# Kernel optimization log

Measured on AMD Instinct MI355X. Metric: run time of the kernel, lower is better.

The kernel has to match this reference:

```python
"""Hybrid decoder block: macaron SwiGLU pair around three parallel token mixers
(chunkwise retention, differential attention, memory cross-attention) merged by
per-channel sigmoid gates (Griffin-style), then one output projection.

Inputs:
  x         (BATCH, SEQ, D_MODEL) float32   residual stream
  mem       (BATCH, MEM_LEN, D_MODEL) float32 fixed memory tokens
  positions (BATCH, SEQ) int32              absolute positions (contiguous per row)
  per-layer parameters stacked along a leading DEPTH axis
Output:
  (BATCH, SEQ, D_MODEL)
"""
import math
import jax, jax.numpy as jnp
from jax import lax
import numpy as np

D_MODEL = 1024
BATCH = 8
SEQ = 2048
DEPTH = 1

MEM_LEN = 256
RET_HEADS = 4
RET_DK = 256
RET_DV = 512
RET_CHUNK = 128
ROPE_BASE = 10000.0
DIFF_HEADS = 8
DIFF_D = 64
Q_BLOCK = 128
MEM_HEADS = 4
MEM_D = 256
D_FF = 2816
FFN_RES = 0.5
EPS = 1e-6
NEG = -1e30
N_BRANCH = 3

RET_QK_W = RET_HEADS * RET_DK
RET_V_W = RET_HEADS * RET_DV
DIFF_QK_W = DIFF_HEADS * 2 * DIFF_D
DIFF_V_W = DIFF_HEADS * 2 * DIFF_D
MEM_Q_W = MEM_HEADS * MEM_D
IN_SPLITS = (RET_QK_W, RET_QK_W, RET_V_W, RET_V_W, DIFF_QK_W, DIFF_QK_W, DIFF_V_W, MEM_Q_W, N_BRANCH * D_MODEL)
IN_WIDTH = sum(IN_SPLITS)


def rms_norm(x, g=None):
    xf = x.astype(jnp.float32)
    y = xf * lax.rsqrt(jnp.mean(xf * xf, axis=-1, keepdims=True) + EPS)
    if g is not None:
        y = y * g.astype(jnp.float32)
    return y.astype(x.dtype)


def swiglu_ffn(h, w_in, w_out):
    gate, up = jnp.split(h @ w_in, 2, axis=-1)
    return (jax.nn.silu(gate) * up) @ w_out


def rotary(x, positions):
    half = x.shape[-1] // 2
    inv = ROPE_BASE ** (-jnp.arange(half, dtype=jnp.float32) / half)
    ang = positions.astype(jnp.float32)[..., None] * inv
    cos = jnp.cos(ang)[:, :, None, :]
    sin = jnp.sin(ang)[:, :, None, :]
    x1, x2 = x[..., :half], x[..., half:]
    return jnp.concatenate([x1 * cos - x2 * sin, x1 * sin + x2 * cos], axis=-1)


def retention(q, k, v, positions):
    """Chunkwise-recurrent multi-scale retention. q,k (B,S,H,dk), v (B,S,H,dv) -> (B,S,H,dv) f32."""
    B, S, H, dk = q.shape
    dv = v.shape[-1]
    C = RET_CHUNK
    n = S // C
    q = rotary(q.astype(jnp.float32), positions)
    k = rotary(k.astype(jnp.float32), positions) * (dk ** -0.5)
    v = v.astype(jnp.float32)

    def chunks(t):
        return t.reshape(B, n, C, H, t.shape[-1]).transpose(1, 0, 3, 2, 4)

    log_g = jnp.log1p(-(2.0 ** (-5.0 - jnp.arange(H, dtype=jnp.float32))))
    idx = jnp.arange(C, dtype=jnp.float32)
    dist = idx[:, None] - idx[None, :]
    intra_decay = jnp.where(dist >= 0, jnp.exp(log_g[:, None, None] * jnp.maximum(dist, 0.0)), 0.0)
    q_decay = jnp.exp(log_g[:, None] * (idx + 1.0))[:, :, None]
    k_decay = jnp.exp(log_g[:, None] * (C - 1.0 - idx))[:, :, None]
    chunk_decay = jnp.exp(log_g * C)[:, None, None]

    def step(state, qkv):
        qc, kc, vc = qkv
        scores = jnp.einsum('bhid,bhjd->bhij', qc, kc) * intra_decay
        out = (jnp.einsum('bhij,bhje->bhie', scores, vc)
               + jnp.einsum('bhid,bhde->bhie', qc * q_decay, state))
        state = chunk_decay * state + jnp.einsum('bhjd,bhje->bhde', kc * k_decay, vc)
        return state, out

    state0 = jnp.zeros((B, H, dk, dv), jnp.float32)
    _, out = lax.scan(step, state0, (chunks(q), chunks(k), chunks(v)))
    return out.transpose(1, 0, 3, 2, 4).reshape(B, S, H, dv)


def diff_attention(q, k, v, lam):
    """Causal differential attention, NoPE, swept over 128-query blocks.
    q,k (B,S,H,2,d) (already QK-normed), v (B,S,H,2d) -> (B,S,H,2d)."""
    B, S, H, _, d = q.shape
    nb = S // Q_BLOCK
    kh = k.transpose(0, 2, 3, 1, 4)
    vh = v.transpose(0, 2, 1, 3)
    qb = q.transpose(0, 2, 3, 1, 4).reshape(B, H, 2, nb, Q_BLOCK, d).transpose(3, 0, 1, 2, 4, 5)
    starts = jnp.arange(nb) * Q_BLOCK
    kpos = jnp.arange(S)
    scale = d ** -0.5

    def block(args):
        qblk, start = args
        s = jnp.einsum('bhcqd,bhckd->bhcqk', qblk, kh).astype(jnp.float32) * scale
        qpos = start + jnp.arange(Q_BLOCK)
        s = jnp.where(kpos[None, :] <= qpos[:, None], s, NEG)
        p = jax.nn.softmax(s, axis=-1)
        a = p[:, :, 0] - lam * p[:, :, 1]
        return jnp.einsum('bhqk,bhke->bhqe', a.astype(vh.dtype), vh)

    out = lax.map(block, (qb, starts))
    return out.transpose(1, 0, 3, 2, 4).reshape(B, S, H, 2 * d)


def memory_attention(q, k, v):
    """Cross-attention into memory tokens. q (B,S,H,d), k,v (B,M,H,d) -> (B,S,H,d)."""
    s = jnp.einsum('bshd,bmhd->bhsm', q, k).astype(jnp.float32) * (q.shape[-1] ** -0.5)
    p = jax.nn.softmax(s, axis=-1)
    return jnp.einsum('bhsm,bmhd->bshd', p.astype(v.dtype), v)


def setup_inputs(seed: int = 0) -> dict:
    key = jax.random.key(seed)
    ks = jax.random.split(key, 32)
    f32 = jnp.float32

    def normal(k, shape, scale):
        return jax.random.normal(k, shape, f32) * scale

    def gain(k, shape):
        return 1.0 + 0.02 * jax.random.normal(k, shape, f32)

    L = DEPTH
    start = jax.random.randint(ks[2], (BATCH, 1), 0, 1024)
    positions = (start + jnp.arange(SEQ)[None, :]).astype(jnp.int32)
    return {
        "x": normal(ks[0], (BATCH, SEQ, D_MODEL), 1.0),
        "mem": normal(ks[1], (BATCH, MEM_LEN, D_MODEL), 1.0),
        "positions": positions,
        "g_ffn1": gain(ks[3], (L, D_MODEL)),
        "w_ffn1_in": normal(ks[4], (L, D_MODEL, 2 * D_FF), D_MODEL ** -0.5),
        "w_ffn1_out": normal(ks[5], (L, D_FF, D_MODEL), D_FF ** -0.5),
        "g_mix": gain(ks[6], (L, D_MODEL)),
        "w_in": normal(ks[7], (L, D_MODEL, IN_WIDTH), D_MODEL ** -0.5),
        "g_diff_q": gain(ks[8], (L, DIFF_D)),
        "g_diff_k": gain(ks[9], (L, DIFF_D)),
        "lam_q1": normal(ks[10], (L, DIFF_D), 0.1),
        "lam_k1": normal(ks[11], (L, DIFF_D), 0.1),
        "lam_q2": normal(ks[12], (L, DIFF_D), 0.1),
        "lam_k2": normal(ks[13], (L, DIFF_D), 0.1),
        "g_diff_out": gain(ks[14], (L, 2 * DIFF_D)),
        "g_mem_q": gain(ks[15], (L, MEM_D)),
        "g_mem_k": gain(ks[16], (L, MEM_D)),
        "g_mem": gain(ks[17], (L, D_MODEL)),
        "w_mem_kv": normal(ks[18], (L, D_MODEL, 2 * MEM_Q_W), D_MODEL ** -0.5),
        "w_br_ret": normal(ks[19], (L, RET_V_W, D_MODEL), RET_V_W ** -0.5),
        "w_br_diff": normal(ks[20], (L, DIFF_V_W, D_MODEL), DIFF_V_W ** -0.5),
        "w_br_mem": normal(ks[21], (L, MEM_Q_W, D_MODEL), MEM_Q_W ** -0.5),
        "w_o": normal(ks[22], (L, D_MODEL, D_MODEL), D_MODEL ** -0.5),
        "g_ffn2": gain(ks[23], (L, D_MODEL)),
        "w_ffn2_in": normal(ks[24], (L, D_MODEL, 2 * D_FF), D_MODEL ** -0.5),
        "w_ffn2_out": normal(ks[25], (L, D_FF, D_MODEL), D_FF ** -0.5),
    }


def reference(x, mem, positions, g_ffn1, w_ffn1_in, w_ffn1_out, g_mix, w_in,
              g_diff_q, g_diff_k, lam_q1, lam_k1, lam_q2, lam_k2, g_diff_out,
              g_mem_q, g_mem_k, g_mem, w_mem_kv, w_br_ret, w_br_diff, w_br_mem,
              w_o, g_ffn2, w_ffn2_in, w_ffn2_out):
    B, S, _ = x.shape
    M = mem.shape[1]
    offsets = np.cumsum(IN_SPLITS)[:-1].tolist()
    for l in range(DEPTH):
        lam_init = 0.8 - 0.6 * math.exp(-0.3 * l)

        x = x + FFN_RES * swiglu_ffn(rms_norm(x, g_ffn1[l]), w_ffn1_in[l], w_ffn1_out[l])

        h = rms_norm(x, g_mix[l])
        rq, rk, rv, rg, dq, dk, dv, mq, gates = jnp.split(h @ w_in[l], offsets, axis=-1)

        ret = retention(rq.reshape(B, S, RET_HEADS, RET_DK), rk.reshape(B, S, RET_HEADS, RET_DK),
                        rv.reshape(B, S, RET_HEADS, RET_DV), positions)
        ret = rms_norm(ret) * jax.nn.silu(rg.reshape(B, S, RET_HEADS, RET_DV).astype(jnp.float32))
        ret = ret.reshape(B, S, RET_V_W).astype(x.dtype)

        lam = (jnp.exp(jnp.sum(lam_q1[l].astype(jnp.float32) * lam_k1[l].astype(jnp.float32)))
               - jnp.exp(jnp.sum(lam_q2[l].astype(jnp.float32) * lam_k2[l].astype(jnp.float32)))
               + lam_init)
        dqn = rms_norm(dq.reshape(B, S, DIFF_HEADS, 2, DIFF_D), g_diff_q[l])
        dkn = rms_norm(dk.reshape(B, S, DIFF_HEADS, 2, DIFF_D), g_diff_k[l])
        dif = diff_attention(dqn, dkn, dv.reshape(B, S, DIFF_HEADS, 2 * DIFF_D), lam)
        dif = (rms_norm(dif, g_diff_out[l]) * (1.0 - lam_init)).reshape(B, S, DIFF_V_W)

        mk, mv = jnp.split(rms_norm(mem, g_mem[l]) @ w_mem_kv[l], 2, axis=-1)
        mo = memory_attention(rms_norm(mq.reshape(B, S, MEM_HEADS, MEM_D), g_mem_q[l]),
                              rms_norm(mk.reshape(B, M, MEM_HEADS, MEM_D), g_mem_k[l]),
                              mv.reshape(B, M, MEM_HEADS, MEM_D)).reshape(B, S, MEM_Q_W)

        gt = jax.nn.sigmoid(gates.reshape(B, S, N_BRANCH, D_MODEL))
        y = (gt[:, :, 0] * (ret @ w_br_ret[l])
             + gt[:, :, 1] * (dif @ w_br_diff[l])
             + gt[:, :, 2] * (mo @ w_br_mem[l]))
        x = x + y @ w_o[l]

        x = x + FFN_RES * swiglu_ffn(rms_norm(x, g_ffn2[l]), w_ffn2_in[l], w_ffn2_out[l])
    return x
```

## Files before the change

### kernel.hip

```cpp
#include <hip/hip_runtime.h>
#include <cstdio>
#include <cstdint>

#define LAS __attribute__((address_space(3)))
#define GAS __attribute__((address_space(1)))
typedef unsigned short bf16_t;
typedef short bf16x8 __attribute__((ext_vector_type(8)));
typedef float f32x4 __attribute__((ext_vector_type(4)));
typedef float f32x2 __attribute__((ext_vector_type(2)));
typedef unsigned u32x4 __attribute__((ext_vector_type(4)));
typedef unsigned u32x2 __attribute__((ext_vector_type(2)));

constexpr int NB = 8, SEQ = 2048, DM = 1024, TOK = NB * SEQ, MEML = 256, DFF = 2816;
constexpr int NMIX = 8192;
constexpr float EPS = 1e-6f;
constexpr float LOG2E = 1.4426950408889634f;
constexpr float C2Q = 0.125f * LOG2E;
constexpr float LAM_INIT = 0.2f;

constexpr size_t MiB = 1u << 20;
constexpr size_t WS_CTL = 0, CTL_ZERO_BYTES = 1 * MiB;
constexpr size_t WS_SSQ1 = 1 * MiB, WS_SSQ2 = 2 * MiB;
constexpr size_t WS_MKN = 3 * MiB, WS_MVT = 7 * MiB;
constexpr size_t WS_WMIX = 11 * MiB;
constexpr size_t WS_XB = 27 * MiB;
constexpr size_t WS_RET = 59 * MiB;
constexpr size_t WS_DIF = 123 * MiB;
constexpr size_t WS_MO = 155 * MiB;
constexpr size_t WS_Q = 187 * MiB, WS_K = 191 * MiB, WS_KTS = 195 * MiB, WS_VT = 199 * MiB, WS_DQ = 207 * MiB, WS_DK = 211 * MiB,
                 WS_DV = 215 * MiB, WS_MQ = 219 * MiB, WS_O0 = 223 * MiB, WS_O1 = 227 * MiB, WS_S = 231 * MiB;
constexpr size_t WS_ROT = 247 * MiB;
constexpr size_t WS_WRG = 249 * MiB;
constexpr size_t WS_ACT = 59 * MiB;
constexpr size_t WS_WF1I = 147 * MiB, WS_WF1O = 158 * MiB;
constexpr size_t WS_MEMN = 164 * MiB, WS_MKVRAW = 168 * MiB, WS_WMKV = 176 * MiB;
constexpr size_t WS_WGATE = 11 * MiB, WS_WBRR = 17 * MiB, WS_WBRD = 21 * MiB, WS_WBRM = 23 * MiB, WS_WO = 25 * MiB;
constexpr size_t WS_Y = 187 * MiB, WS_STASH = 219 * MiB;
constexpr size_t WS_WF2I = 59 * MiB, WS_WF2O = 70 * MiB, WS_ACT2 = 76 * MiB;
constexpr size_t WS_END = 256 * MiB;

constexpr int CW_BAR = 4096;

constexpr int RING_BYTES = 131072, LDSCTL_OFF = RING_BYTES, MISC_OFF = LDSCTL_OFF + 320, LDS_BYTES = 147456;
constexpr int NWAVES = 8;

__device__ __forceinline__ unsigned cvt_pk_bf16(float lo, float hi) { unsigned r; asm volatile("v_cvt_pk_bf16_f32 %0, %1, %2" : "=v"(r) : "v"(lo), "v"(hi)); return r; }
__device__ __forceinline__ u32x2 pack4(f32x4 v) { u32x2 w; w.x = cvt_pk_bf16(v[0], v[1]); w.y = cvt_pk_bf16(v[2], v[3]); return w; }
__device__ __forceinline__ unsigned short bf16_1(float v) { return (unsigned short)(cvt_pk_bf16(v, 0.f) & 0xffffu); }
__device__ __forceinline__ float bf2f(unsigned short b) { return __uint_as_float(((unsigned)b) << 16); }
__device__ __forceinline__ float siluf(float x) { return x * __builtin_amdgcn_rcpf(1.0f + __builtin_amdgcn_exp2f(-x * LOG2E)); }
__device__ __forceinline__ float sigmf(float x) { return __builtin_amdgcn_rcpf(1.0f + __builtin_amdgcn_exp2f(-x * LOG2E)); }
__device__ __forceinline__ float row_rs(const float* ssq, int row) {
    const f32x4 a = *(const f32x4*)(ssq + (size_t)row * 4);
    return __builtin_amdgcn_rsqf(((a[0] + a[1]) + (a[2] + a[3])) * (1.0f / 1024.0f) + EPS);
}
__device__ __forceinline__ int opaque_tid() { int t = threadIdx.x; asm volatile("" : "+v"(t)); return t; }
__device__ __forceinline__ f32x4 mfma16(bf16x8 a, bf16x8 b, f32x4 c) { return __builtin_amdgcn_mfma_f32_16x16x32_bf16(a, b, c, 0, 0, 0); }

namespace pg8 {
constexpr int BM = 256, BK = 64, HALF = 128, HTB = HALF * BK * 2, STAGE_BYTES = 8 * HTB, NXCD = 8, WGM = 8;
__host__ __device__ __forceinline__ int lds_byte(int r, int c) { const int st = (r >> 4) * 2 + (c >> 5), rr = r & 15, cc = c & 31, ob = rr * 64 + cc * 2; return st * 1024 + (ob ^ (((ob >> 9) & 1) << 5)); }
__host__ __device__ __forceinline__ void stage_rc(int b, int& R, int& C) { const int st = b / 1024, sb = b % 1024, swz = sb ^ (((sb >> 9) & 1) << 5); R = (st >> 1) * 16 + swz / 64; C = (st & 1) * 32 + (swz % 64) / 2; }
struct Unit { int pm, pn, ui; };
struct Gemm { const bf16_t* A; const bf16_t* Bt; int M, N, K; };
struct StaticOrder {
    int nM, nN, nwg, G, c;
    __host__ __device__ void init(int M, int N, int G_, int c_) { nM = M / BM; nN = N / BM; nwg = nM * nN; G = G_; c = c_; }
    __host__ __device__ bool next(int i, Unit& u) const {
        const long L = (long)i * G + c; if (L >= nwg) return false;
        int wgid = (int)L; { const int q = nwg / NXCD, r = nwg % NXCD, xcd = wgid % NXCD, off = wgid / NXCD; wgid = (xcd < r ? xcd * (q + 1) : r * (q + 1) + (xcd - r) * q) + off; }
        const int nig = WGM * nN, gid = wgid / nig, fm = gid * WGM, gsz = (nM - fm) < WGM ? (nM - fm) : WGM;
        u.pm = fm + ((wgid % nig) % gsz); u.pn = (wgid % nig) / gsz; u.ui = i; return true;
    }
};
template <class Epi>
__device__ __forceinline__ void gemm_phase(LAS unsigned char* lds, const Gemm g, const StaticOrder& S, const Epi& E) {
    const int tid = opaque_tid(), wid = __builtin_amdgcn_readfirstlane(tid >> 6), lane = tid & 63, wr = wid >> 2, wc = wid & 3, fr = lane & 15, fq = lane >> 4;
    const int K = g.K, nt = K / BK;
    unsigned voffA[2];
#pragma unroll
    for (int i = 0; i < 2; ++i) { int R, C; stage_rc(tid * 16 + i * 8192, R, C); voffA[i] = (unsigned)(R * K + C) * 2u; }
    const size_t kstep = (size_t)(BK * 2);
    const size_t hstep = (size_t)HALF * K * 2;
    const size_t tstep = 2 * hstep;
    const unsigned ldsw = (unsigned)wid * 1024u;
    const int aoff = lds_byte(wr * 64 + fr, fq * 8), boff = lds_byte(wc * 32 + fr, fq * 8);
#define PG8_SA(b, h) (((b) * 2 + (h)) * HTB)
#define PG8_SB(b, h) ((4 + (b) * 2 + (h)) * HTB)
#define PG8_STAGE(bufoff, gbase, voff) do { _Pragma("unroll") for (int _i = 0; _i < 2; ++_i) \
        __builtin_amdgcn_global_load_lds((const unsigned*)((const char*)(gbase) + (voff)[_i]), (LAS unsigned*)(lds + (bufoff) + ldsw + _i * 8192), 16, 0, 0); } while (0)
#define PG8_LDA(dst, b, h) do { _Pragma("unroll") for (int m = 0; m < 4; ++m) _Pragma("unroll") for (int k = 0; k < 2; ++k) dst[m][k] = *(const LAS bf16x8*)(lds + PG8_SA(b, h) + aoff + m * 2048 + k * 1024); } while (0)
#define PG8_LDB(dst, b, h) do { _Pragma("unroll") for (int n = 0; n < 2; ++n) _Pragma("unroll") for (int k = 0; k < 2; ++k) dst[n][k] = *(const LAS bf16x8*)(lds + PG8_SB(b, h) + boff + n * 2048 + k * 1024); } while (0)
#define PG8_MMA(ai, bj, At, Bt) do { __builtin_amdgcn_s_setprio(1); _Pragma("unroll") for (int m = 0; m < 4; ++m) _Pragma("unroll") for (int n = 0; n < 2; ++n) _Pragma("unroll") for (int k = 0; k < 2; ++k) \
        acc[ai][bj][m][n] = __builtin_amdgcn_mfma_f32_16x16x32_bf16(Bt[n][k], At[m][k], acc[ai][bj][m][n], 0, 0, 0); __builtin_amdgcn_s_setprio(0); } while (0)
// ... 640 lines not shown
    const int nblk = nrows / 32, kb = item / nblk, nb = item % nblk, k0 = 64 * kb, n0 = 32 * nb, s0 = srccol(n0);
#pragma unroll 8
    for (int i = 0; i < 32; ++i) { const int kk = 2 * i + (lane >> 5); float v = W[(size_t)(k0 + kk) * ld + s0 + (lane & 31)]; if (gk) v *= gk[k0 + kk]; scr[kk * 33 + (lane & 31)] = v; }
    LDS_WAIT(); asm volatile("" ::: "memory");
    const int c = lane & 7;
#pragma unroll
    for (int j = 0; j < 4; ++j) { const int n = (lane >> 3) + 8 * j; const LAS float* s = scr + (8 * c) * 33 + n;
        u32x4 o; o.x = cvt_pk_bf16(s[0 * 33], s[1 * 33]); o.y = cvt_pk_bf16(s[2 * 33], s[3 * 33]); o.z = cvt_pk_bf16(s[4 * 33], s[5 * 33]); o.w = cvt_pk_bf16(s[6 * 33], s[7 * 33]);
        *(u32x4*)(WT + (size_t)(n0 + n) * K + k0 + 8 * c) = o; }
    LDS_WAIT(); asm volatile("" ::: "memory");
}
struct ColIdent { int off; __device__ __forceinline__ int operator()(int r) const { return off + r; } };
struct ColSwiglu { __device__ __forceinline__ int operator()(int r) const { return ((r >> 7) & 1) * DFF + (r >> 8) * 128 + (r & 127); } };
struct ColMix { __device__ __forceinline__ int operator()(int r) const {
    const int tile = r >> 8, p = r & 255, o = 64 * ((p >> 5) & 3) + 32 * (p >> 7) + (p & 31);
    if (tile < 16) return r;
    if (tile < 20) return 6144 + (tile - 16) * 256 + o;
    if (tile < 24) return 7168 + (tile - 20) * 256 + o;
    if (tile < 28) return 8192 + (tile - 24) * 256 + p;
    return 9216 + (tile - 28) * 256 + p; } };
template <class F>
__device__ __forceinline__ void transpose_all(const float* W, int K, int ld, bf16_t* WT, int nrows, F srccol, const float* gk, LAS float* scr, int gw, int ngw, int lane) {
    const int nitems = (K / 64) * (nrows / 32);
    for (int it = gw; it < nitems; it += ngw) transpose_item(W, K, ld, WT, nrows, srccol, gk, scr, it, lane);
}
__device__ __forceinline__ void rms_row_to_bf16(const float* xrow, const float* gain, bf16_t* orow, int lane) {
    const f32x4* xr = (const f32x4*)xrow + lane; const f32x4* gr = (const f32x4*)gain + lane;
    f32x4 v[4]; float s = 0.f;
#pragma unroll
    for (int j = 0; j < 4; ++j) { v[j] = xr[64 * j]; s += (v[j][0] * v[j][0] + v[j][1] * v[j][1]) + (v[j][2] * v[j][2] + v[j][3] * v[j][3]); }
    const float r = __builtin_amdgcn_rsqf(wave_sum(s) * (1.f / 1024.f) + EPS);
    u32x2* o8 = (u32x2*)orow + lane;
#pragma unroll
    for (int j = 0; j < 4; ++j) o8[64 * j] = pack4(v[j] * r * gr[64 * j]);
}
__device__ __forceinline__ void rot_table(const int* pos, float* rot, int gt, int ngt) {
    for (int idx = gt; idx < SEQ * 128; idx += ngt) {
        const int s = idx >> 7, i = idx & 127;
        const float inv = exp2f(-(float)i * (13.287712379549449f / 128.0f));
        const float ang = (float)pos[s] * inv;
        const float kq = rintf(ang * 0.6366197723675814f);
        float r = fmaf(-kq, 1.5703125f, ang); r = fmaf(-kq, 4.837512969970703125e-4f, r); r = fmaf(-kq, 7.54978995489188216e-8f, r);
        const float r2 = r * r;
        const float sn = r + r * r2 * (-1.6666667e-1f + r2 * (8.3333333e-3f + r2 * (-1.9841270e-4f + r2 * 2.7557319e-6f)));
        const float cn = 1.0f + r2 * (-0.5f + r2 * (4.1666668e-2f + r2 * (-1.3888889e-3f + r2 * (2.4801587e-5f + r2 * -2.7557319e-7f))));
        const int qd = ((int)kq) & 3;
        const float c = (qd == 0) ? cn : (qd == 1) ? -sn : (qd == 2) ? -cn : sn;
        const float sv = (qd == 0) ? sn : (qd == 1) ? cn : (qd == 2) ? -sn : -cn;
        *(f32x2*)(rot + (size_t)idx * 2) = (f32x2){c, sv};
    }
}

constexpr int SCN_LD = 136, SCN_V_OFF = 32 * SCN_LD * 2;
__device__ __forceinline__ void scan_unit(int u, const bf16_t* kts, const bf16_t* vt, bf16_t* S, LAS unsigned char* lds) {
    const int tid = opaque_tid(), lane = tid & 63, wave = __builtin_amdgcn_readfirstlane(tid >> 6);
    const int fr = lane & 15, fq = lane >> 4, h = u >> 6, dg = (u >> 3) & 7, eg = u & 7, wd = wave & 1, we = wave >> 1;
    LAS bf16_t* lk = (LAS bf16_t*)lds; LAS bf16_t* lv = (LAS bf16_t*)(lds + SCN_V_OFF);
    const float gC = __builtin_amdgcn_exp2f(128.0f * log2f(1.0f - __builtin_amdgcn_exp2f(-5.0f - (float)h)));
    f32x4 acc = (f32x4){0.f, 0.f, 0.f, 0.f};
    const bf16_t* ksrc = kts + (size_t)(h * 256 + 32 * dg + (tid >> 4)) * SEQ + (tid & 15) * 8;
    const bf16_t* vsrc = vt + (size_t)(h * 512 + 64 * eg + (tid >> 4)) * SEQ + (tid & 15) * 8;
    u32x4 pk = *(const u32x4*)ksrc, pv0 = *(const u32x4*)vsrc, pv1 = *(const u32x4*)(vsrc + (size_t)32 * SEQ);
    bf16_t* sdst = S + ((size_t)(h * 16) * 512 + 64 * eg + 16 * we + fr) * 256 + 32 * dg + 16 * wd + 4 * fq;
#pragma unroll 1
    for (int c = 0; c < 16; ++c) {
        *(u32x2*)(sdst + (size_t)c * 512 * 256) = pack4(acc);
        if (c == 15) break;
        __syncthreads();
        *(LAS u32x4*)(lk + (tid >> 4) * SCN_LD + (tid & 15) * 8) = pk;
        *(LAS u32x4*)(lv + (tid >> 4) * SCN_LD + (tid & 15) * 8) = pv0;
        *(LAS u32x4*)(lv + (32 + (tid >> 4)) * SCN_LD + (tid & 15) * 8) = pv1;
        __syncthreads();
        if (c < 14) { pk = *(const u32x4*)(ksrc + (c + 1) * 128); pv0 = *(const u32x4*)(vsrc + (c + 1) * 128); pv1 = *(const u32x4*)(vsrc + (size_t)32 * SEQ + (c + 1) * 128); }
        f32x4 tm = (f32x4){0.f, 0.f, 0.f, 0.f};
#pragma unroll
        for (int ks = 0; ks < 4; ++ks) {
            const bf16x8 a = *(const LAS bf16x8*)(lk + (16 * wd + fr) * SCN_LD + 32 * ks + 8 * fq);
            const bf16x8 b = *(const LAS bf16x8*)(lv + (16 * we + fr) * SCN_LD + 32 * ks + 8 * fq);
            tm = mfma16(a, b, tm);
        }
        acc = acc * gC + tm;
    }
    __syncthreads();
}
constexpr int RQ_LD = 264, SC_LD = 136, RO_SC_OFF = 128 * RQ_LD * 2, RO_PART_OFF = RO_SC_OFF + 128 * SC_LD * 2;
__device__ __forceinline__ void retout_unit(int h, int c, int eh, const bf16_t* q, const bf16_t* k, const bf16_t* vt, const bf16_t* S, bf16_t* ret  , float* rssq, LAS unsigned char* lds) {
    const int tid = opaque_tid(), lane = tid & 63, wave = __builtin_amdgcn_readfirstlane(tid >> 6);
    const int fr = lane & 15, fq = lane >> 4;
    LAS bf16_t* ql = (LAS bf16_t*)lds; LAS bf16_t* sc = (LAS bf16_t*)(lds + RO_SC_OFF); LAS float* part = (LAS float*)(lds + RO_PART_OFF);
    const float lg2 = log2f(1.0f - __builtin_amdgcn_exp2f(-5.0f - (float)h));
    const int tok0 = c * 128;
#pragma unroll
    for (int i = 0; i < 8; ++i) { const int p = tid + 512 * i, row = p >> 5, c16 = p & 31;
        *(LAS u32x4*)(ql + row * RQ_LD + c16 * 8) = *(const u32x4*)(q + (size_t)(tok0 + row) * 1024 + h * 256 + c16 * 8); }
    const bf16_t* sp = S + ((size_t)((h * 16 + c) * 512 + 256 * eh + 32 * wave + fr)) * 256 + 8 * fq;
    const bf16_t* vp = vt + (size_t)(h * 512 + 256 * eh + 32 * wave + fr) * SEQ + tok0 + 8 * fq;
    __syncthreads();
    {
        const int ti = wave; const int i = 16 * ti + fr;
        bf16x8 qf[8];
#pragma unroll
        for (int ks = 0; ks < 8; ++ks) qf[ks] = *(const LAS bf16x8*)(ql + (16 * ti + fr) * RQ_LD + 32 * ks + 8 * fq);
        const bf16_t* kp = k + (size_t)(tok0 + fr) * 1024 + h * 256 + 8 * fq;
#pragma unroll
        for (int tj = 0; tj < 8; ++tj) {
            if (tj <= (ti | 1)) {
                f32x4 v = (f32x4){0.f, 0.f, 0.f, 0.f};
                if (tj <= ti) {
                    f32x4 s2 = (f32x4){0.f, 0.f, 0.f, 0.f};
#pragma unroll
                    for (int ks = 0; ks < 8; ++ks) { const bf16x8 kf = *(const bf16x8*)(kp + (size_t)(16 * tj) * 1024 + 32 * ks); s2 = mfma16(kf, qf[ks], s2); }
#pragma unroll
                    for (int r = 0; r < 4; ++r) { const int j = 16 * tj + 4 * fq + r; v[r] = (i >= j) ? s2[r] * __builtin_amdgcn_exp2f(lg2 * (float)(i - j)) : 0.f; }
                }
                *(LAS u32x2*)(sc + (16 * ti + fr) * SC_LD + 16 * tj + 4 * fq) = pack4(v);
            }
        }
    }
    __syncthreads();
    f32x4 acc[8][2];
#pragma unroll
    for (int a = 0; a < 8; ++a)
#pragma unroll
        for (int b = 0; b < 2; ++b) acc[a][b] = (f32x4){0.f, 0.f, 0.f, 0.f};
#pragma unroll
    for (int ks = 0; ks < 8; ++ks) {
        bf16x8 sf[2], qf[8];
#pragma unroll
        for (int t = 0; t < 2; ++t) sf[t] = *(const bf16x8*)(sp + (size_t)(16 * t) * 256 + 32 * ks);
#pragma unroll
        for (int t = 0; t < 8; ++t) qf[t] = *(const LAS bf16x8*)(ql + (16 * t + fr) * RQ_LD + 32 * ks + 8 * fq);
#pragma unroll
        for (int a = 0; a < 8; ++a)
#pragma unroll
            for (int b = 0; b < 2; ++b) acc[a][b] = mfma16(sf[b], qf[a], acc[a][b]);
    }
#pragma unroll
    for (int a = 0; a < 8; ++a) { const float qd = __builtin_amdgcn_exp2f(lg2 * (float)(16 * a + fr + 1));
#pragma unroll
        for (int b = 0; b < 2; ++b) acc[a][b] = acc[a][b] * qd; }
#pragma unroll
    for (int ks = 0; ks < 4; ++ks) {
        bf16x8 vf[2];
#pragma unroll
        for (int t = 0; t < 2; ++t) vf[t] = *(const bf16x8*)(vp + (size_t)(16 * t) * SEQ + 32 * ks);
#pragma unroll
        for (int a = 0; a < 8; ++a) {
            if (a >= 2 * ks) {
                const bf16x8 pf = *(const LAS bf16x8*)(sc + (16 * a + fr) * SC_LD + 32 * ks + 8 * fq);
#pragma unroll
                for (int b = 0; b < 2; ++b) acc[a][b] = mfma16(vf[b], pf, acc[a][b]);
            }
        }
    }
#pragma unroll
    for (int a = 0; a < 8; ++a) {
        float ss = 0.f;
#pragma unroll
        for (int b = 0; b < 2; ++b) { const f32x4 t = acc[a][b]; ss += (t[0] * t[0] + t[1] * t[1]) + (t[2] * t[2] + t[3] * t[3]); }
        ss += __shfl_xor(ss, 16); ss += __shfl_xor(ss, 32);
        if (fq == 0) part[wave * 128 + 16 * a + fr] = ss;
    }
    __syncthreads();
    if (tid < 128) {
        float tot = 0.f;
#pragma unroll
        for (int w = 0; w < 8; ++w) tot += part[w * 128 + tid];
        rssq[(size_t)(tok0 + tid) * 8 + 2 * h + eh] = tot;
    }
#pragma unroll
// ... 53 lines not shown
    }
    l += __shfl_xor(l, 16); l += __shfl_xor(l, 32);
    const float rl = __builtin_amdgcn_rcpf(l);
    LDS_WAIT(); asm volatile("" ::: "memory");
    bf16x8 pf[8];
#pragma unroll
    for (int ks = 0; ks < 8; ++ks) pf[ks] = *(const LAS bf16x8*)(pl + fr * PL_LD + 32 * ks + 8 * fq);
#pragma unroll
    for (int dc = 0; dc < 4; ++dc) {
        __syncthreads();
#pragma unroll
        for (int i = 0; i < 4; ++i) { const int p = tid + 512 * i; *(LAS u32x4*)(kv + (p >> 5) * PL_LD + (p & 31) * 8) = pre[i]; }
        __syncthreads();
        if (dc < 3) {
#pragma unroll
            for (int i = 0; i < 4; ++i) { const int p = tid + 512 * i; pre[i] = *(const u32x4*)(vsrc + (size_t)(64 * (dc + 1) + (p >> 5)) * 256 + (p & 31) * 8); }
        }
#pragma unroll
        for (int tl = 0; tl < 4; ++tl) {
            f32x4 a = (f32x4){0.f, 0.f, 0.f, 0.f};
#pragma unroll
            for (int ks = 0; ks < 8; ++ks) { const bf16x8 vf = *(const LAS bf16x8*)(kv + (16 * tl + fr) * PL_LD + 32 * ks + 8 * fq); a = mfma16(vf, pf[ks], a); }
            *(u32x2*)(mo + (size_t)row * 1024 + h * 256 + 64 * dc + 16 * tl + 4 * fq) = pack4(a * rl);
        }
    }
    __syncthreads();
}
__device__ __forceinline__ void dif_row(const bf16_t* o0, const bf16_t* o1, bf16_t* dif, const float* gout, float lam, int lane) {
    const u32x4* a = (const u32x4*)o0 + 2 * lane; const u32x4* b = (const u32x4*)o1 + 2 * lane;
    float d[16]; float ss = 0.f;
#pragma unroll
    for (int v = 0; v < 2; ++v) { const u32x4 x = a[v], y = b[v];
#pragma unroll
        for (int w = 0; w < 4; ++w) { const float x0 = __uint_as_float(x[w] << 16), x1 = __uint_as_float(x[w] & 0xffff0000u), y0 = __uint_as_float(y[w] << 16), y1 = __uint_as_float(y[w] & 0xffff0000u);
            const float d0 = x0 - lam * y0, d1 = x1 - lam * y1; d[v * 8 + w * 2] = d0; d[v * 8 + w * 2 + 1] = d1; ss += d0 * d0 + d1 * d1; } }
    ss += __shfl_xor(ss, 1); ss += __shfl_xor(ss, 2); ss += __shfl_xor(ss, 4);
    const float rn = __builtin_amdgcn_rsqf(ss * (1.0f / 128.0f) + EPS) * (1.0f - LAM_INIT);
    const float* gp = gout + (lane & 7) * 16;
    u32x4 o[2];
#pragma unroll
    for (int v = 0; v < 2; ++v)
#pragma unroll
        for (int w = 0; w < 4; ++w) o[v][w] = cvt_pk_bf16(d[v * 8 + w * 2] * rn * gp[v * 8 + w * 2], d[v * 8 + w * 2 + 1] * rn * gp[v * 8 + w * 2 + 1]);
    u32x4* op = (u32x4*)dif + 2 * lane; op[0] = o[0]; op[1] = o[1];
}

#ifndef PH_MASK
#define PH_MASK 0xffffffffu
#endif
#define PH(n) ((PH_MASK >> (n)) & 1u)
#ifndef DUP_MASK
#define DUP_MASK 0u
#endif
#define REP(n) _Pragma("unroll 1") for (int rep_ = 0; rep_ < 1 + (int)((DUP_MASK >> (n)) & 1u); ++rep_)
struct Args { const void* in[26]; float* out; unsigned char* ws; };
#define CAS __attribute__((address_space(4)))
__device__ __forceinline__ const void* karg(int i) { typedef const GAS void* gptr; const CAS gptr* p = (const CAS gptr*)__builtin_amdgcn_kernarg_segment_ptr(); asm volatile("" : "+s"(p)); return (const void*)p[i]; }
#define INP(i) ((const float*)karg(i))
#define WSP(T, off) ((T*)((unsigned char*)karg(27) + (off)))
#define OUTP ((float*)karg(26))
__global__ void __launch_bounds__(NWAVES * 64, 2) mk_fwd(Args args) {
    extern __shared__ __attribute__((aligned(16))) unsigned char lds_raw[];
    LAS unsigned char* lds = (LAS unsigned char*)lds_raw;
    volatile LAS unsigned* MISC = (volatile LAS unsigned*)(lds + MISC_OFF);
    const int G = gridDim.x, bx = blockIdx.x;
    for (int u = threadIdx.x; u < (LDS_BYTES - LDSCTL_OFF) / 4; u += NWAVES * 64) ((LAS unsigned*)(lds + LDSCTL_OFF))[u] = 0u;
    __syncthreads();
    (void)xcd_barrier_post((unsigned*)WSP(unsigned, WS_CTL) + CW_BAR, MISC + 8);
#define GRID_BAR() do { XcdBarrier b_; b_.bar = (unsigned*)WSP(unsigned, WS_CTL) + CW_BAR; b_.x = xb_xcc_id(); b_.st = (volatile LAS unsigned*)(lds + MISC_OFF) + 8; xcd_barrier(b_); } while (0)
    const int NGW = G * NWAVES, NGT = G * NWAVES * 64;
#define LANE_VARS() const int tid = opaque_tid(), lane = tid & 63, wave = __builtin_amdgcn_readfirstlane(tid >> 6); LAS float* scr = (LAS float*)(lds + wave * 16384); \
    const int gw = bx * NWAVES + wave, gt = bx * (NWAVES * 64) + tid; (void)scr; (void)gw; (void)gt; (void)lane

    REP(0) if (PH(0)) {
        LANE_VARS();
        transpose_all(INP(4), 1024, 2 * DFF, WSP(bf16_t, WS_WF1I), 2 * DFF, ColSwiglu{}, nullptr, scr, gw, NGW, lane);
        transpose_all(INP(5), DFF, 1024, WSP(bf16_t, WS_WF1O), 1024, ColIdent{0}, nullptr, scr, gw, NGW, lane);
        transpose_all(INP(18), 1024, 2048, WSP(bf16_t, WS_WMKV), 2048, ColIdent{0}, nullptr, scr, gw, NGW, lane);
        transpose_all(INP(7), 1024, 13312, WSP(bf16_t, WS_WMIX), NMIX, ColMix{}, INP(6), scr, gw, NGW, lane);
        transpose_all(INP(7), 1024, 13312, WSP(bf16_t, WS_WRG), 2048, ColIdent{4096}, INP(6), scr, gw, NGW, lane);
        { const float* x = INP(0); const float* g1 = INP(3); bf16_t* xb = WSP(bf16_t, WS_XB);
          for (int m = gw; m < TOK; m += NGW) rms_row_to_bf16(x + (size_t)m * DM, g1, xb + (size_t)m * DM, lane); }
        { const float* mem = INP(1); const float* gm = INP(17); bf16_t* memn = WSP(bf16_t, WS_MEMN);
          for (int m = gw; m < NB * MEML; m += NGW) rms_row_to_bf16(mem + (size_t)m * DM, gm, memn + (size_t)m * DM, lane); }
        rot_table((const int*)karg(2), WSP(float, WS_ROT), gt, NGT);
    }
    GRID_BAR();

    REP(1) if (PH(1)) {
        pg8::Gemm g{WSP(bf16_t, WS_XB), WSP(bf16_t, WS_WF1I), TOK, 2 * DFF, 1024}; pg8::StaticOrder S; S.init(TOK, 2 * DFF, G, bx);
        EpiSwiglu E{WSP(bf16_t, WS_ACT), nullptr};
        pg8::gemm_phase(lds, g, S, E);
    }
    if (PH(2)) {
        pg8::Gemm g{WSP(bf16_t, WS_MEMN), WSP(bf16_t, WS_WMKV), NB * MEML, 2048, 1024}; pg8::StaticOrder S; S.init(NB * MEML, 2048, G, (bx + G / 2) % G);
        EpiPlain E{WSP(bf16_t, WS_MKVRAW), 2048};
        pg8::gemm_phase(lds, g, S, E);
    }
    GRID_BAR();

    REP(3) if (PH(3)) {
        pg8::Gemm g{WSP(bf16_t, WS_ACT), WSP(bf16_t, WS_WF1O), TOK, 1024, DFF}; pg8::StaticOrder S; S.init(TOK, 1024, G, bx);
        EpiResid E{INP(0), OUTP, WSP(bf16_t, WS_XB), WSP(float, WS_SSQ1), 0.5f, (rep_ == 1 && ((DUP_MASK >> 23) & 1u)) ? 1 : 0};
        pg8::gemm_phase(lds, g, S, E);
    }
    if (PH(0)) {
        LANE_VARS();
        const bf16_t* mkvraw = WSP(bf16_t, WS_MKVRAW); bf16_t* mkn = WSP(bf16_t, WS_MKN); bf16_t* mvt = WSP(bf16_t, WS_MVT);
        const float* g_mem_k = INP(16); const float* g_mem_q = INP(15);
        for (int j = gw; j < NB * MEML * 4; j += NGW) {
            const int row = j >> 2, h = j & 3;
            const u32x2 w = *((const u32x2*)(mkvraw + (size_t)row * 2048 + h * 256) + lane);
            f32x4 v = (f32x4){__uint_as_float(w.x << 16), __uint_as_float(w.x & 0xffff0000u), __uint_as_float(w.y << 16), __uint_as_float(w.y & 0xffff0000u)};
            const float ss = wave_sum((v[0] * v[0] + v[1] * v[1]) + (v[2] * v[2] + v[3] * v[3]));
            const float rn = __builtin_amdgcn_rsqf(ss * (1.0f / 256.0f) + EPS);
            const f32x4 gk = *((const f32x4*)g_mem_k + lane), gq = *((const f32x4*)g_mem_q + lane);
            *((u32x2*)(mkn + (size_t)row * 1024 + h * 256) + lane) = pack4(v * rn * gk * gq);
        }
        for (int idx = gt; idx < NB * 4 * 256 * 256; idx += NGT) {
            const int key = idx & 255, d = (idx >> 8) & 255, bh = idx >> 16, b = bh >> 2, h = bh & 3;
            mvt[idx] = mkvraw[(size_t)(b * 256 + key) * 2048 + 1024 + h * 256 + d];
        }
    }
    GRID_BAR();

    for (int gb = 0; gb < NB; ++gb) {
        REP(4) if (PH(4)) {
            pg8::Gemm g{WSP(bf16_t, WS_XB) + (size_t)gb * SEQ * DM, WSP(bf16_t, WS_WMIX), SEQ, NMIX, 1024}; pg8::StaticOrder S; S.init(SEQ, NMIX, G, bx);
            prep_rs(WSP(float, WS_SSQ1), gb * SEQ, S, lds);
            EpiMix E{(const LAS float*)(lds + RTAB_OFF), WSP(float, WS_ROT), WSP(unsigned char, 0), INP(8), INP(9)};
            pg8::gemm_phase(lds, g, S, E);
        }
        GRID_BAR();
        REP(5) for (int u = bx; u < 256; u += G) {
            if (!(rep_ == 1 && ((DUP_MASK >> 21) & 1u))) { __syncthreads(); if (PH(5)) scan_unit(255 - u, WSP(bf16_t, WS_KTS), WSP(bf16_t, WS_VT), WSP(bf16_t, WS_S), lds); }
            if (u >= 192 && !(rep_ == 1 && ((DUP_MASK >> 19) & 1u))) {
                const int e = 255 - u;
                { const int m = e; __syncthreads();
                       if (PH(7) && !(rep_ == 1 && ((DUP_MASK >> 22) & 1u))) memattn_unit(gb, m >> 4, m & 15, WSP(bf16_t, WS_MQ), WSP(bf16_t, WS_MKN), WSP(bf16_t, WS_MVT), WSP(bf16_t, WS_MO) + (size_t)gb * SEQ * 1024, lds); }
            }
            if (!(rep_ == 1 && ((DUP_MASK >> 20) & 1u))) {
                const int qb = 7 - (u >> 5), rem = u & 31, hc = rem >> 1, vh = rem & 1, hh = hc >> 1, cc = hc & 1;
                __syncthreads();
                if (PH(6)) attn_body::attn_unit<8>(hc, 2 * hh + vh, qb, WSP(const attn_body::bf16, WS_DQ), WSP(const attn_body::bf16, WS_DK), WSP(const attn_body::bf16, WS_DV),
                                        WSP(attn_body::bf16, (cc ? WS_O1 : WS_O0)), (char*)lds_raw);
            }
        }
        GRID_BAR();
        REP(8) for (int idx = bx; idx < 128; idx += G) if (PH(8)) retout_unit(idx >> 5, (idx >> 1) & 15, idx & 1, WSP(bf16_t, WS_Q), WSP(bf16_t, WS_K), WSP(bf16_t, WS_VT), WSP(bf16_t, WS_S),
                                                                     WSP(bf16_t, WS_RET) + (size_t)gb * SEQ * 2048, WSP(float, WS_SSQ2) + (size_t)gb * SEQ * 8, lds);
        if (PH(0)) {
            LANE_VARS();
            const float s1 = wave_sum(INP(10)[lane] * INP(11)[lane]), s2 = wave_sum(INP(12)[lane] * INP(13)[lane]); const float lam = __expf(s1) - __expf(s2) + LAM_INIT;
            const bf16_t* bo0 = WSP(bf16_t, WS_O0); const bf16_t* bo1 = WSP(bf16_t, WS_O1); bf16_t* difb = WSP(bf16_t, WS_DIF); const float* gdo = INP(14);
            for (int r = gw; r < SEQ; r += NGW) dif_row(bo0 + (size_t)r * 1024, bo1 + (size_t)r * 1024, difb + ((size_t)gb * SEQ + r) * 1024, gdo, lam, lane);
            if (gb + 1 < NB) rot_table((const int*)karg(2) + (gb + 1) * SEQ, WSP(float, WS_ROT), gt, NGT);
        }
        GRID_BAR();
    }

    if (PH(9)) {
        pg8::Gemm g{WSP(bf16_t, WS_XB), WSP(bf16_t, WS_WRG), TOK, 2048, 1024}; pg8::StaticOrder S; S.init(TOK, 2048, G, bx);
        prep_rs(WSP(float, WS_SSQ1), 0, S, lds);
        EpiRg E{(const LAS float*)(lds + RTAB_OFF), WSP(bf16_t, WS_RET), WSP(float, WS_SSQ2)};
        pg8::gemm_phase(lds, g, S, E);
    }
    if (PH(0)) {
        LANE_VARS();
        transpose_all(INP(7), 1024, 13312, WSP(bf16_t, WS_WGATE), 3072, ColIdent{10240}, INP(6), scr, gw, NGW, lane);
        transpose_all(INP(19), 2048, 1024, WSP(bf16_t, WS_WBRR), 1024, ColIdent{0}, nullptr, scr, gw, NGW, lane);
        transpose_all(INP(20), 1024, 1024, WSP(bf16_t, WS_WBRD), 1024, ColIdent{0}, nullptr, scr, gw, NGW, lane);
        transpose_all(INP(21), 1024, 1024, WSP(bf16_t, WS_WBRM), 1024, ColIdent{0}, nullptr, scr, gw, NGW, lane);
        transpose_all(INP(22), 1024, 1024, WSP(bf16_t, WS_WO), 1024, ColIdent{0}, nullptr, scr, gw, NGW, lane);
    }
    GRID_BAR();

    REP(10) if (PH(10)) {
        pg8::StaticOrder S; S.init(TOK, 1024, G, bx);
        prep_rs(WSP(float, WS_SSQ1), 0, S, lds);
#pragma unroll 1
        for (int job = 0; job < 6; ++job) {
            const int kbr = job >> 1, isterm = job & 1;
            const bf16_t* A = isterm ? (kbr == 0 ? WSP(bf16_t, WS_RET) : kbr == 1 ? WSP(bf16_t, WS_DIF) : WSP(bf16_t, WS_MO)) : WSP(bf16_t, WS_XB);
            const bf16_t* Bt = isterm ? (kbr == 0 ? WSP(bf16_t, WS_WBRR) : kbr == 1 ? WSP(bf16_t, WS_WBRD) : WSP(bf16_t, WS_WBRM)) : WSP(bf16_t, WS_WGATE) + (size_t)kbr * 1024 * 1024;
            pg8::Gemm g{A, Bt, TOK, 1024, (isterm && kbr == 0) ? 2048 : 1024};
            EpiP5 E{isterm, (const LAS float*)(lds + RTAB_OFF), WSP(bf16_t, WS_STASH), WSP(bf16_t, WS_Y), kbr == 0};
            pg8::gemm_phase(lds, g, S, E);
        }
    }
    GRID_BAR();

    if (PH(11)) {
        pg8::Gemm g{WSP(bf16_t, WS_Y), WSP(bf16_t, WS_WO), TOK, 1024, 1024}; pg8::StaticOrder S; S.init(TOK, 1024, G, bx);
        EpiResid E{OUTP, OUTP, WSP(bf16_t, WS_XB), WSP(float, WS_SSQ2), 1.0f, 0};
        pg8::gemm_phase(lds, g, S, E);
    }
    if (PH(0)) {
        LANE_VARS();
        transpose_all(INP(24), 1024, 2 * DFF, WSP(bf16_t, WS_WF2I), 2 * DFF, ColSwiglu{}, INP(23), scr, gw, NGW, lane);
        transpose_all(INP(25), DFF, 1024, WSP(bf16_t, WS_WF2O), 1024, ColIdent{0}, nullptr, scr, gw, NGW, lane);
    }
    GRID_BAR();

    if (PH(12)) {
        pg8::Gemm g{WSP(bf16_t, WS_XB), WSP(bf16_t, WS_WF2I), TOK, 2 * DFF, 1024}; pg8::StaticOrder S; S.init(TOK, 2 * DFF, G, bx);
        prep_rs(WSP(float, WS_SSQ2), 0, S, lds);
        EpiSwiglu E{WSP(bf16_t, WS_ACT2), (const LAS float*)(lds + RTAB_OFF)};
        pg8::gemm_phase(lds, g, S, E);
    }
    GRID_BAR();

    if (PH(13)) {
        pg8::Gemm g{WSP(bf16_t, WS_ACT2), WSP(bf16_t, WS_WF2O), TOK, 1024, DFF}; pg8::StaticOrder S; S.init(TOK, 1024, G, bx);
        EpiResid E{OUTP, OUTP, nullptr, nullptr, 0.5f, 0};
        pg8::gemm_phase(lds, g, S, E);
    }
}

extern "C" void kernel_launch(void* const* d_in, const int* in_sizes, int n_in, void* d_out, int out_size, void* d_ws, size_t ws_size, hipStream_t stream) {
    static int grid = 0;
    if (grid == 0) {
        if (n_in != 26 || ws_size < WS_END) { fprintf(stderr, "kernel_launch: unexpected inputs (n_in %d, ws %zu)\n", n_in, ws_size); grid = -1; return; }
        int dev = 0, cus = 0;
        if (hipGetDevice(&dev) != hipSuccess || hipDeviceGetAttribute(&cus, hipDeviceAttributeMultiprocessorCount, dev) != hipSuccess) { grid = -1; return; }
        if (hipFuncSetAttribute((const void*)mk_fwd, hipFuncAttributeMaxDynamicSharedMemorySize, LDS_BYTES) != hipSuccess) { fprintf(stderr, "kernel_launch: hipFuncSetAttribute failed\n"); grid = -1; return; }
        grid = cus;
    }
    if (grid < 0) return;
    (void)hipMemsetAsync((char*)d_ws + WS_CTL, 0, CTL_ZERO_BYTES, stream);
    Args a{};
    for (int i = 0; i < 26; ++i) a.in[i] = d_in[i];
    a.out = (float*)d_out; a.ws = (unsigned char*)d_ws;
    hipLaunchKernelGGL(mk_fwd, dim3(grid), dim3(NWAVES * 64), LDS_BYTES, stream, a);
}
```

Baseline: 2.185 ms.

## Replace per-batch grid barriers with scan-completion flags and defer diff-attention normalization

Removes one grid barrier per batch slice by letting retention-output units spin on per-head atomic counters that the scan units bump after writing their state chunks, rather than waiting at a full grid barrier. The diff-attention output normalization for batch gb is moved into the next iteration, after the mixer GEMM, and the last batch's normalization moves to the weight-transpose phase. This lets scan, retention output, diff attention and memory attention interleave in one scheduling loop. It also adds a PROBE_K compile-time pass that can re-run a prefix of phases, and a timeout flag on the spin-wait. Both the spin-waits and the reordering add deadlock and memory-ordering risk.

```diff
diff --git a/kernel.hip b/kernel.hip
--- a/kernel.hip
+++ b/kernel.hip
@@ -40,6 +40,7 @@
 constexpr size_t WS_END = 256 * MiB;
 
 constexpr int CW_BAR = 4096;
+constexpr int CW_SCAN = 16384;
 
 constexpr int RING_BYTES = 131072, LDSCTL_OFF = RING_BYTES, MISC_OFF = LDSCTL_OFF + 320, LDS_BYTES = 147456;
 constexpr int NWAVES = 8;
@@ -786,7 +787,7 @@
 }
 
 constexpr int SCN_LD = 136, SCN_V_OFF = 32 * SCN_LD * 2;
-__device__ __forceinline__ void scan_unit(int u, const bf16_t* kts, const bf16_t* vt, bf16_t* S, LAS unsigned char* lds) {
+__device__ __forceinline__ void scan_unit(int u, const bf16_t* kts, const bf16_t* vt, bf16_t* S, LAS unsigned char* lds, unsigned* done  ) {
     const int tid = opaque_tid(), lane = tid & 63, wave = __builtin_amdgcn_readfirstlane(tid >> 6);
     const int fr = lane & 15, fq = lane >> 4, h = u >> 6, dg = (u >> 3) & 7, eg = u & 7, wd = wave & 1, we = wave >> 1;
     LAS bf16_t* lk = (LAS bf16_t*)lds; LAS bf16_t* lv = (LAS bf16_t*)(lds + SCN_V_OFF);
@@ -798,7 +799,8 @@
     bf16_t* sdst = S + ((size_t)(h * 16) * 512 + 64 * eg + 16 * we + fr) * 256 + 32 * dg + 16 * wd + 4 * fq;
 #pragma unroll 1
     for (int c = 0; c < 16; ++c) {
-        *(u32x2*)(sdst + (size_t)c * 512 * 256) = pack4(acc);
+        { const u32x2 w = pack4(acc);
+          __hip_atomic_store((unsigned long long*)(sdst + (size_t)c * 512 * 256), ((unsigned long long)w.y << 32) | w.x, __ATOMIC_RELAXED, __HIP_MEMORY_SCOPE_AGENT); }
         if (c == 15) break;
         __syncthreads();
         *(LAS u32x4*)(lk + (tid >> 4) * SCN_LD + (tid & 15) * 8) = pk;
@@ -815,10 +817,12 @@
         }
         acc = acc * gC + tm;
     }
+    asm volatile("s_waitcnt vmcnt(0)" ::: "memory");
     __syncthreads();
+    if (tid == 0) __hip_atomic_fetch_add(done + ((h * 2 + (eg >> 2)) * 64), 1u, __ATOMIC_RELAXED, __HIP_MEMORY_SCOPE_AGENT);
 }
 constexpr int RQ_LD = 264, SC_LD = 136, RO_SC_OFF = 128 * RQ_LD * 2, RO_PART_OFF = RO_SC_OFF + 128 * SC_LD * 2;
-__device__ __forceinline__ void retout_unit(int h, int c, int eh, const bf16_t* q, const bf16_t* k, const bf16_t* vt, const bf16_t* S, bf16_t* ret  , float* rssq, LAS unsigned char* lds) {
+__device__ __forceinline__ void retout_unit(int h, int c, int eh, const bf16_t* q, const bf16_t* k, const bf16_t* vt, const bf16_t* S, bf16_t* ret  , float* rssq, LAS unsigned char* lds, unsigned* done, unsigned* tmo) {
     const int tid = opaque_tid(), lane = tid & 63, wave = __builtin_amdgcn_readfirstlane(tid >> 6);
     const int fr = lane & 15, fq = lane >> 4;
     LAS bf16_t* ql = (LAS bf16_t*)lds; LAS bf16_t* sc = (LAS bf16_t*)(lds + RO_SC_OFF); LAS float* part = (LAS float*)(lds + RO_PART_OFF);
@@ -850,6 +854,15 @@
                 *(LAS u32x2*)(sc + (16 * ti + fr) * SC_LD + 16 * tj + 4 * fq) = pack4(v);
             }
         }
+    }
+    if (tid < 64) {
+        unsigned* f = done + ((h * 2 + eh) * 64); unsigned sp = 0;
+        while ((unsigned)__builtin_amdgcn_readfirstlane(__hip_atomic_load(f, __ATOMIC_RELAXED, __HIP_MEMORY_SCOPE_AGENT)) < 32u) {
+            __builtin_amdgcn_s_sleep(2);
+            if (++sp > (1u << 20)) { if (tid == 0) __hip_atomic_store(tmo, 1u, __ATOMIC_RELAXED, __HIP_MEMORY_SCOPE_AGENT); break; }
+        }
+        __builtin_amdgcn_fence(__ATOMIC_ACQUIRE, "agent");
+        asm volatile("s_waitcnt vmcnt(0)" ::: "memory");
     }
     __syncthreads();
     f32x4 acc[8][2];
@@ -1009,6 +1022,10 @@
 #ifndef DUP_MASK
 #define DUP_MASK 0u
 #endif
+#ifndef PROBE_K
+#define PROBE_K (-1)
+#endif
+#define RUNP(k) (pass_ == 1 || (k) <= PROBE_K)
 #define REP(n) _Pragma("unroll 1") for (int rep_ = 0; rep_ < 1 + (int)((DUP_MASK >> (n)) & 1u); ++rep_)
 struct Args { const void* in[26]; float* out; unsigned char* ws; };
 #define CAS __attribute__((address_space(4)))
@@ -1029,6 +1046,9 @@
 #define LANE_VARS() const int tid = opaque_tid(), lane = tid & 63, wave = __builtin_amdgcn_readfirstlane(tid >> 6); LAS float* scr = (LAS float*)(lds + wave * 16384); \
     const int gw = bx * NWAVES + wave, gt = bx * (NWAVES * 64) + tid; (void)scr; (void)gw; (void)gt; (void)lane
 
+#pragma unroll 1
+    for (int pass_ = (PROBE_K >= 0 ? 0 : 1); pass_ < 2; ++pass_) {
+    if (RUNP(0)) {
     REP(0) if (PH(0)) {
         LANE_VARS();
         transpose_all(INP(4), 1024, 2 * DFF, WSP(bf16_t, WS_WF1I), 2 * DFF, ColSwiglu{}, nullptr, scr, gw, NGW, lane);
@@ -1043,7 +1063,9 @@
         rot_table((const int*)karg(2), WSP(float, WS_ROT), gt, NGT);
     }
     GRID_BAR();
-
+    }
+
+    if (RUNP(1)) {
     REP(1) if (PH(1)) {
         pg8::Gemm g{WSP(bf16_t, WS_XB), WSP(bf16_t, WS_WF1I), TOK, 2 * DFF, 1024}; pg8::StaticOrder S; S.init(TOK, 2 * DFF, G, bx);
         EpiSwiglu E{WSP(bf16_t, WS_ACT), nullptr};
@@ -1055,7 +1077,9 @@
         pg8::gemm_phase(lds, g, S, E);
     }
     GRID_BAR();
-
+    }
+
+    if (RUNP(2)) {
     REP(3) if (PH(3)) {
         pg8::Gemm g{WSP(bf16_t, WS_ACT), WSP(bf16_t, WS_WF1O), TOK, 1024, DFF}; pg8::StaticOrder S; S.init(TOK, 1024, G, bx);
         EpiResid E{INP(0), OUTP, WSP(bf16_t, WS_XB), WSP(float, WS_SSQ1), 0.5f, (rep_ == 1 && ((DUP_MASK >> 23) & 1u)) ? 1 : 0};
@@ -1080,7 +1104,9 @@
         }
     }
     GRID_BAR();
-
+    }
+
+    if (RUNP(3))
     for (int gb = 0; gb < NB; ++gb) {
         REP(4) if (PH(4)) {
             pg8::Gemm g{WSP(bf16_t, WS_XB) + (size_t)gb * SEQ * DM, WSP(bf16_t, WS_WMIX), SEQ, NMIX, 1024}; pg8::StaticOrder S; S.init(SEQ, NMIX, G, bx);
@@ -1088,34 +1114,36 @@
             EpiMix E{(const LAS float*)(lds + RTAB_OFF), WSP(float, WS_ROT), WSP(unsigned char, 0), INP(8), INP(9)};
             pg8::gemm_phase(lds, g, S, E);
         }
-        GRID_BAR();
-        REP(5) for (int u = bx; u < 256; u += G) {
-            if (!(rep_ == 1 && ((DUP_MASK >> 21) & 1u))) { __syncthreads(); if (PH(5)) scan_unit(255 - u, WSP(bf16_t, WS_KTS), WSP(bf16_t, WS_VT), WSP(bf16_t, WS_S), lds); }
-            if (u >= 192 && !(rep_ == 1 && ((DUP_MASK >> 19) & 1u))) {
-                const int e = 255 - u;
-                { const int m = e; __syncthreads();
-                       if (PH(7) && !(rep_ == 1 && ((DUP_MASK >> 22) & 1u))) memattn_unit(gb, m >> 4, m & 15, WSP(bf16_t, WS_MQ), WSP(bf16_t, WS_MKN), WSP(bf16_t, WS_MVT), WSP(bf16_t, WS_MO) + (size_t)gb * SEQ * 1024, lds); }
-            }
-            if (!(rep_ == 1 && ((DUP_MASK >> 20) & 1u))) {
-                const int qb = 7 - (u >> 5), rem = u & 31, hc = rem >> 1, vh = rem & 1, hh = hc >> 1, cc = hc & 1;
-                __syncthreads();
-                if (PH(6)) attn_body::attn_unit<8>(hc, 2 * hh + vh, qb, WSP(const attn_body::bf16, WS_DQ), WSP(const attn_body::bf16, WS_DK), WSP(const attn_body::bf16, WS_DV),
-                                        WSP(attn_body::bf16, (cc ? WS_O1 : WS_O0)), (char*)lds_raw);
-            }
-        }
-        GRID_BAR();
-        REP(8) for (int idx = bx; idx < 128; idx += G) if (PH(8)) retout_unit(idx >> 5, (idx >> 1) & 15, idx & 1, WSP(bf16_t, WS_Q), WSP(bf16_t, WS_K), WSP(bf16_t, WS_VT), WSP(bf16_t, WS_S),
-                                                                     WSP(bf16_t, WS_RET) + (size_t)gb * SEQ * 2048, WSP(float, WS_SSQ2) + (size_t)gb * SEQ * 8, lds);
-        if (PH(0)) {
+        if (gb > 0) {
             LANE_VARS();
             const float s1 = wave_sum(INP(10)[lane] * INP(11)[lane]), s2 = wave_sum(INP(12)[lane] * INP(13)[lane]); const float lam = __expf(s1) - __expf(s2) + LAM_INIT;
             const bf16_t* bo0 = WSP(bf16_t, WS_O0); const bf16_t* bo1 = WSP(bf16_t, WS_O1); bf16_t* difb = WSP(bf16_t, WS_DIF); const float* gdo = INP(14);
-            for (int r = gw; r < SEQ; r += NGW) dif_row(bo0 + (size_t)r * 1024, bo1 + (size_t)r * 1024, difb + ((size_t)gb * SEQ + r) * 1024, gdo, lam, lane);
-            if (gb + 1 < NB) rot_table((const int*)karg(2) + (gb + 1) * SEQ, WSP(float, WS_ROT), gt, NGT);
+            for (int r = gw; r < SEQ; r += NGW) dif_row(bo0 + (size_t)r * 1024, bo1 + (size_t)r * 1024, difb + ((size_t)(gb - 1) * SEQ + r) * 1024, gdo, lam, lane);
         }
         GRID_BAR();
-    }
-
+        {
+            unsigned* done = (unsigned*)WSP(unsigned, WS_CTL) + CW_SCAN + ((pass_ * NB + gb) * 8) * 64; unsigned* tmo = (unsigned*)WSP(unsigned, WS_CTL) + CW_BAR + XB_TMO;
+            for (int u = bx; u < 256; u += G) { __syncthreads(); if (PH(5)) scan_unit(u, WSP(bf16_t, WS_KTS), WSP(bf16_t, WS_VT), WSP(bf16_t, WS_S), lds, done); }
+            for (int slot = bx; slot < 256; slot += G) {
+                const int grp = slot >> 5, j = slot & 31;
+                if (grp >= 4) { const int ro = (grp - 4) * 32 + j; __syncthreads();
+                    if (PH(8)) retout_unit(ro >> 5, (ro >> 1) & 15, ro & 1, WSP(bf16_t, WS_Q), WSP(bf16_t, WS_K), WSP(bf16_t, WS_VT), WSP(bf16_t, WS_S),
+                                           WSP(bf16_t, WS_RET) + (size_t)gb * SEQ * 2048, WSP(float, WS_SSQ2) + (size_t)gb * SEQ * 8, lds, done, tmo); }
+                {
+                    const int qb = 7 - grp, hc = j >> 1, vh = j & 1, hh = hc >> 1, cc = hc & 1;
+                    __syncthreads();
+                    if (PH(6)) attn_body::attn_unit<8>(hc, 2 * hh + vh, qb, WSP(const attn_body::bf16, WS_DQ), WSP(const attn_body::bf16, WS_DK), WSP(const attn_body::bf16, WS_DV),
+                                            WSP(attn_body::bf16, (cc ? WS_O1 : WS_O0)), (char*)lds_raw);
+                }
+                if (grp == 2 || grp == 3) { const int m = (grp - 2) * 32 + j; __syncthreads();
+                    if (PH(7)) memattn_unit(gb, m >> 4, m & 15, WSP(bf16_t, WS_MQ), WSP(bf16_t, WS_MKN), WSP(bf16_t, WS_MVT), WSP(bf16_t, WS_MO) + (size_t)gb * SEQ * 1024, lds); }
+            }
+            if (gb + 1 < NB) { LANE_VARS(); rot_table((const int*)karg(2) + (gb + 1) * SEQ, WSP(float, WS_ROT), gt, NGT); }
+        }
+        GRID_BAR();
+    }
+
+    if (RUNP(4)) {
     if (PH(9)) {
         pg8::Gemm g{WSP(bf16_t, WS_XB), WSP(bf16_t, WS_WRG), TOK, 2048, 1024}; pg8::StaticOrder S; S.init(TOK, 2048, G, bx);
         prep_rs(WSP(float, WS_SSQ1), 0, S, lds);
@@ -1124,6 +1152,9 @@
     }
     if (PH(0)) {
         LANE_VARS();
+        { const float s1 = wave_sum(INP(10)[lane] * INP(11)[lane]), s2 = wave_sum(INP(12)[lane] * INP(13)[lane]); const float lam = __expf(s1) - __expf(s2) + LAM_INIT;
+          const bf16_t* bo0 = WSP(bf16_t, WS_O0); const bf16_t* bo1 = WSP(bf16_t, WS_O1); bf16_t* difb = WSP(bf16_t, WS_DIF); const float* gdo = INP(14);
+          for (int r = gw; r < SEQ; r += NGW) dif_row(bo0 + (size_t)r * 1024, bo1 + (size_t)r * 1024, difb + ((size_t)(NB - 1) * SEQ + r) * 1024, gdo, lam, lane); }
         transpose_all(INP(7), 1024, 13312, WSP(bf16_t, WS_WGATE), 3072, ColIdent{10240}, INP(6), scr, gw, NGW, lane);
         transpose_all(INP(19), 2048, 1024, WSP(bf16_t, WS_WBRR), 1024, ColIdent{0}, nullptr, scr, gw, NGW, lane);
         transpose_all(INP(20), 1024, 1024, WSP(bf16_t, WS_WBRD), 1024, ColIdent{0}, nullptr, scr, gw, NGW, lane);
@@ -1131,7 +1162,9 @@
         transpose_all(INP(22), 1024, 1024, WSP(bf16_t, WS_WO), 1024, ColIdent{0}, nullptr, scr, gw, NGW, lane);
     }
     GRID_BAR();
-
+    }
+
+    if (RUNP(5)) {
     REP(10) if (PH(10)) {
         pg8::StaticOrder S; S.init(TOK, 1024, G, bx);
         prep_rs(WSP(float, WS_SSQ1), 0, S, lds);
@@ -1146,7 +1179,9 @@
         }
     }
     GRID_BAR();
-
+    }
+
+    if (RUNP(6)) {
     if (PH(11)) {
         pg8::Gemm g{WSP(bf16_t, WS_Y), WSP(bf16_t, WS_WO), TOK, 1024, 1024}; pg8::StaticOrder S; S.init(TOK, 1024, G, bx);
         EpiResid E{OUTP, OUTP, WSP(bf16_t, WS_XB), WSP(float, WS_SSQ2), 1.0f, 0};
@@ -1158,7 +1193,9 @@
         transpose_all(INP(25), DFF, 1024, WSP(bf16_t, WS_WF2O), 1024, ColIdent{0}, nullptr, scr, gw, NGW, lane);
     }
     GRID_BAR();
-
+    }
+
+    if (RUNP(7)) {
     if (PH(12)) {
         pg8::Gemm g{WSP(bf16_t, WS_XB), WSP(bf16_t, WS_WF2I), TOK, 2 * DFF, 1024}; pg8::StaticOrder S; S.init(TOK, 2 * DFF, G, bx);
         prep_rs(WSP(float, WS_SSQ2), 0, S, lds);
@@ -1166,11 +1203,15 @@
         pg8::gemm_phase(lds, g, S, E);
     }
     GRID_BAR();
-
+    }
+
+    if (RUNP(8))
     if (PH(13)) {
         pg8::Gemm g{WSP(bf16_t, WS_ACT2), WSP(bf16_t, WS_WF2O), TOK, 1024, DFF}; pg8::StaticOrder S; S.init(TOK, 1024, G, bx);
         EpiResid E{OUTP, OUTP, nullptr, nullptr, 0.5f, 0};
         pg8::gemm_phase(lds, g, S, E);
+    }
+    if (pass_ == 0) GRID_BAR();
     }
 }
 
```

Measured after the change: 2.064 ms. -5.5%, faster.
